# Optimization experiments

Hardware: AMD Instinct MI355X
Metric: run time of the kernel (lower is better)

The kernel has to match this reference:

```python
"""Hybrid bidirectional encoder block: parallel differential-attention and multi-head-latent-attention branches with per-channel sigmoid-gated merge, followed by a dense SwiGLU FFN.

Inputs:  x_prompt (BATCH, SEQ, D_MODEL), x_sample (DEC_BATCH, DEC_SEQ, D_MODEL), plus weights stacked on a leading DEPTH axis.
Outputs: (y_prompt (BATCH, SEQ, D_MODEL), y_sample (DEC_BATCH, DEC_SEQ, D_MODEL)), both computed with the same parameter arrays.
"""
import math
import jax, jax.numpy as jnp
from jax import lax
import numpy as np

D_MODEL = 2048
BATCH = 1
SEQ = 8192
DEPTH = 1
DEC_BATCH = 1
DEC_SEQ = 16384

DA_HEADS = 8
DA_QK_DIM = 64
DA_V_DIM = 2 * DA_QK_DIM
DA_ROT_DIM = DA_QK_DIM // 4
MLA_HEADS = 8
MLA_Q_RANK = 512
MLA_KV_RANK = 512
MLA_NOPE_DIM = 128
MLA_ROPE_DIM = 64
MLA_V_DIM = 128
ROPE_THETA = 500000.0
Q_BLOCK = 128
NORM_EPS = 1e-6
FFN_HIDDEN = -(-8 * D_MODEL // (3 * 256)) * 256
DA_Q_COLS = DA_HEADS * 2 * DA_QK_DIM
DA_K_COLS = DA_HEADS * 2 * DA_QK_DIM
DA_V_COLS = DA_HEADS * DA_V_DIM
GATE_COLS = 2 * D_MODEL
IN_COLS = DA_Q_COLS + DA_K_COLS + DA_V_COLS + MLA_Q_RANK + MLA_KV_RANK + MLA_ROPE_DIM + GATE_COLS
DA_OUT = DA_HEADS * DA_V_DIM
MLA_OUT = MLA_HEADS * MLA_V_DIM


def rmsnorm(x, g):
    xf = x.astype(jnp.float32)
    y = xf * lax.rsqrt(jnp.mean(xf * xf, axis=-1, keepdims=True) + NORM_EPS)
    return (y * g.astype(jnp.float32)).astype(x.dtype)


def rope(x, rot_dim):
    """Rotary (rotate-half) on the first rot_dim dims of the last axis; x is (B, S, ..., d)."""
    s = x.shape[1]
    pos = jnp.arange(s, dtype=jnp.float32)
    inv_freq = ROPE_THETA ** (-jnp.arange(0, rot_dim, 2, dtype=jnp.float32) / rot_dim)
    ang = pos[:, None] * inv_freq[None, :]
    ang = ang.reshape((s,) + (1,) * (x.ndim - 3) + (rot_dim // 2,))
    cos, sin = jnp.cos(ang), jnp.sin(ang)
    xr = x[..., :rot_dim].astype(jnp.float32)
    x1, x2 = xr[..., : rot_dim // 2], xr[..., rot_dim // 2:]
    rot = jnp.concatenate([x1 * cos - x2 * sin, x2 * cos + x1 * sin], axis=-1).astype(x.dtype)
    return jnp.concatenate([rot, x[..., rot_dim:]], axis=-1)


def to_blocks(t):
    """(B, S, ...) -> (S // Q_BLOCK, B, Q_BLOCK, ...)."""
    b, s = t.shape[:2]
    return jnp.moveaxis(t.reshape((b, s // Q_BLOCK, Q_BLOCK) + t.shape[2:]), 1, 0)


def from_blocks(t):
    """(nb, B, Q_BLOCK, ...) -> (B, S, ...)."""
    t = jnp.moveaxis(t, 0, 1)
    return t.reshape((t.shape[0], t.shape[1] * t.shape[2]) + t.shape[3:])


def softmax_f32(s, scale):
    return jax.nn.softmax(s.astype(jnp.float32) * scale, axis=-1)


def diff_attention(q, k, v, lam, subln_g, lambda_init):
    """q, k: (B, S, H, 2, DA_QK_DIM); v: (B, S, H, DA_V_DIM) -> (B, S, H*DA_V_DIM)."""
    b, s = q.shape[:2]
    scale = DA_QK_DIM ** -0.5
    k1, k2 = k[..., 0, :], k[..., 1, :]

    def block(qb):
        a1 = softmax_f32(jnp.einsum('bqhd,bkhd->bhqk', qb[..., 0, :], k1), scale)
        a2 = softmax_f32(jnp.einsum('bqhd,bkhd->bhqk', qb[..., 1, :], k2), scale)
        a = (a1 - lam * a2).astype(v.dtype)
        return jnp.einsum('bhqk,bkhd->bqhd', a, v)

    o = from_blocks(lax.map(block, to_blocks(q)))
    o = rmsnorm(o, subln_g) * (1.0 - lambda_init)
    return o.reshape(b, s, DA_OUT)


def mla_attention(c_q, c_kv, k_rope, q_norm_g, w_q_b, kv_norm_g, w_kv_b):
    """Latent attention: c_q (B,S,Q_RANK), c_kv (B,S,KV_RANK), k_rope (B,S,ROPE_DIM) -> (B,S,H*V)."""
    b, s = c_q.shape[:2]
    q = (rmsnorm(c_q, q_norm_g) @ w_q_b).reshape(b, s, MLA_HEADS, MLA_NOPE_DIM + MLA_ROPE_DIM)
    q_nope, q_rope = q[..., :MLA_NOPE_DIM], rope(q[..., MLA_NOPE_DIM:], MLA_ROPE_DIM)
    kv = (rmsnorm(c_kv, kv_norm_g) @ w_kv_b).reshape(b, s, MLA_HEADS, MLA_NOPE_DIM + MLA_V_DIM)
    k_nope, v = kv[..., :MLA_NOPE_DIM], kv[..., MLA_NOPE_DIM:]
    k_r = rope(k_rope[:, :, None, :], MLA_ROPE_DIM)[:, :, 0, :]
    scale = (MLA_NOPE_DIM + MLA_ROPE_DIM) ** -0.5

    def block(qs):
        qn, qr = qs
        sc = jnp.einsum('bqhd,bkhd->bhqk', qn, k_nope) + jnp.einsum('bqhd,bkd->bhqk', qr, k_r)
        p = softmax_f32(sc, scale).astype(v.dtype)
        return jnp.einsum('bhqk,bkhd->bqhd', p, v)

    o = from_blocks(lax.map(block, (to_blocks(q_nope), to_blocks(q_rope))))
    return o.reshape(b, s, MLA_OUT)


def encoder_layer(x, lambda_init, attn_norm_g, w_in, da_lambda_q1, da_lambda_k1, da_lambda_q2,
                  da_lambda_k2, da_subln_g, mla_q_norm_g, mla_w_q_b, mla_kv_norm_g, mla_w_kv_b,
                  w_branch_da, w_branch_mla, w_out, ffn_norm_g, w_gate, w_up, w_down):
    b, s, _ = x.shape
    h = rmsnorm(x, attn_norm_g)
    proj = h @ w_in
    cuts = np.cumsum([DA_Q_COLS, DA_K_COLS, DA_V_COLS, MLA_Q_RANK, MLA_KV_RANK, MLA_ROPE_DIM]).tolist()
    q_da, k_da, v_da, c_q, c_kv, k_rope, gate_logits = jnp.split(proj, cuts, axis=-1)
    q_da = rope(q_da.reshape(b, s, DA_HEADS, 2, DA_QK_DIM), DA_ROT_DIM)
    k_da = rope(k_da.reshape(b, s, DA_HEADS, 2, DA_QK_DIM), DA_ROT_DIM)
    v_da = v_da.reshape(b, s, DA_HEADS, DA_V_DIM)
    lam = (jnp.exp(jnp.sum(da_lambda_q1.astype(jnp.float32) * da_lambda_k1.astype(jnp.float32)))
           - jnp.exp(jnp.sum(da_lambda_q2.astype(jnp.float32) * da_lambda_k2.astype(jnp.float32)))
           + lambda_init)
    o_da = diff_attention(q_da, k_da, v_da, lam, da_subln_g, lambda_init)
    o_mla = mla_attention(c_q, c_kv, k_rope, mla_q_norm_g, mla_w_q_b, mla_kv_norm_g, mla_w_kv_b)
    gates = jax.nn.sigmoid(gate_logits.astype(jnp.float32)).astype(x.dtype)
    g_da, g_mla = gates[..., :D_MODEL], gates[..., D_MODEL:]
    merged = g_da * (o_da @ w_branch_da) + g_mla * (o_mla @ w_branch_mla)
    x = x + merged @ w_out
    h = rmsnorm(x, ffn_norm_g)
    x = x + (jax.nn.silu(h @ w_gate) * (h @ w_up)) @ w_down
    return x


def trunk(x, attn_norm_g, w_in, da_lambda_q1, da_lambda_k1, da_lambda_q2, da_lambda_k2, da_subln_g,
          mla_q_norm_g, mla_w_q_b, mla_kv_norm_g, mla_w_kv_b, w_branch_da, w_branch_mla, w_out,
          ffn_norm_g, w_gate, w_up, w_down, final_norm_g):
    for l in range(DEPTH):
        lambda_init = 0.8 - 0.6 * math.exp(-0.3 * l)
        x = encoder_layer(x, lambda_init, attn_norm_g[l], w_in[l], da_lambda_q1[l], da_lambda_k1[l],
                          da_lambda_q2[l], da_lambda_k2[l], da_subln_g[l], mla_q_norm_g[l], mla_w_q_b[l],
                          mla_kv_norm_g[l], mla_w_kv_b[l], w_branch_da[l], w_branch_mla[l], w_out[l],
                          ffn_norm_g[l], w_gate[l], w_up[l], w_down[l])
    return rmsnorm(x, final_norm_g)


def setup_inputs(seed: int = 0) -> dict:
    key = jax.random.key(seed)
    ks = jax.random.split(key, 24)

    def w(k, shape, fan_in):
        return jax.random.normal(k, shape, jnp.float32) * fan_in ** -0.5

    def gain(k, shape):
        return 1.0 + 0.02 * jax.random.normal(k, shape, jnp.float32)

    def lam(k):
        return 0.1 * jax.random.normal(k, (DEPTH, DA_QK_DIM), jnp.float32)

    return {
        "x_prompt": jax.random.normal(ks[0], (BATCH, SEQ, D_MODEL), jnp.float32),
        "x_sample": jax.random.normal(ks[1], (DEC_BATCH, DEC_SEQ, D_MODEL), jnp.float32),
        "attn_norm_g": gain(ks[2], (DEPTH, D_MODEL)),
        "w_in": w(ks[3], (DEPTH, D_MODEL, IN_COLS), D_MODEL),
        "da_lambda_q1": lam(ks[4]),
        "da_lambda_k1": lam(ks[5]),
        "da_lambda_q2": lam(ks[6]),
        "da_lambda_k2": lam(ks[7]),
        "da_subln_g": gain(ks[8], (DEPTH, DA_V_DIM)),
        "mla_q_norm_g": gain(ks[9], (DEPTH, MLA_Q_RANK)),
        "mla_w_q_b": w(ks[10], (DEPTH, MLA_Q_RANK, MLA_HEADS * (MLA_NOPE_DIM + MLA_ROPE_DIM)), MLA_Q_RANK),
        "mla_kv_norm_g": gain(ks[11], (DEPTH, MLA_KV_RANK)),
        "mla_w_kv_b": w(ks[12], (DEPTH, MLA_KV_RANK, MLA_HEADS * (MLA_NOPE_DIM + MLA_V_DIM)), MLA_KV_RANK),
        "w_branch_da": w(ks[13], (DEPTH, DA_OUT, D_MODEL), DA_OUT),
        "w_branch_mla": w(ks[14], (DEPTH, MLA_OUT, D_MODEL), MLA_OUT),
        "w_out": w(ks[15], (DEPTH, D_MODEL, D_MODEL), D_MODEL),
        "ffn_norm_g": gain(ks[16], (DEPTH, D_MODEL)),
        "w_gate": w(ks[17], (DEPTH, D_MODEL, FFN_HIDDEN), D_MODEL),
        "w_up": w(ks[18], (DEPTH, D_MODEL, FFN_HIDDEN), D_MODEL),
        "w_down": w(ks[19], (DEPTH, FFN_HIDDEN, D_MODEL), FFN_HIDDEN),
        "final_norm_g": gain(ks[20], (D_MODEL,)),
    }


def reference(x_prompt, x_sample, attn_norm_g, w_in, da_lambda_q1, da_lambda_k1, da_lambda_q2,
              da_lambda_k2, da_subln_g, mla_q_norm_g, mla_w_q_b, mla_kv_norm_g, mla_w_kv_b,
              w_branch_da, w_branch_mla, w_out, ffn_norm_g, w_gate, w_up, w_down, final_norm_g):
    params = (attn_norm_g, w_in, da_lambda_q1, da_lambda_k1, da_lambda_q2, da_lambda_k2, da_subln_g,
              mla_q_norm_g, mla_w_q_b, mla_kv_norm_g, mla_w_kv_b, w_branch_da, w_branch_mla, w_out,
              ffn_norm_g, w_gate, w_up, w_down, final_norm_g)
    y_prompt = trunk(x_prompt, *params)
    y_sample = trunk(x_sample, *params)
    return (y_prompt, y_sample)
```

## Files before the change

kernel.hip:

```cpp
#include <hip/hip_runtime.h>
#include <hip/hip_cooperative_groups.h>
#include <cstdio>
#include <cstdint>
namespace cg = cooperative_groups;

#define LAS __attribute__((address_space(3)))
typedef unsigned short bf16_t;
typedef short bf16x8 __attribute__((ext_vector_type(8)));
typedef short s16x4 __attribute__((ext_vector_type(4)));
typedef float f32x4 __attribute__((ext_vector_type(4)));
typedef float f32x16 __attribute__((ext_vector_type(16)));
typedef unsigned u32x4 __attribute__((ext_vector_type(4)));
typedef unsigned u32x2 __attribute__((ext_vector_type(2)));

constexpr int DM = 2048, S0 = 8192, S1 = 16384, T = S0 + S1;
constexpr int FF = 5632;
constexpr float EPS = 1e-6f;
constexpr float LOG2E = 1.4426950408889634f;

constexpr size_t MiB = 1u << 20;
constexpr size_t WS_SSQ = 0;
constexpr size_t WS_BAR = 2 * MiB;
constexpr size_t WS_RSTD = 2 * MiB + 256 * 1024;
constexpr size_t WS_TDA = 3 * MiB;
// ... 385 lines not shown
#pragma unroll
        for (int ai = 0; ai < 2; ++ai)
#pragma unroll
            for (int m = 0; m < 4; ++m) {
                const int row = row0 + ai * 128 + m * 16;
                const float rs = rstd[row];
                f32x4 a[2];
#pragma unroll
                for (int n = 0; n < 2; ++n) { const f32x4 gt = acc[ai][0][m][n] * rs, up = acc[ai][1][m][n] * rs;
#pragma unroll
                    for (int e = 0; e < 4; ++e) a[n][e] = gt[e] * sigmoidf_(gt[e]) * up[e]; }
                *(u32x4*)(ACT + (size_t)row * FF + pn * 128 + cl) = pack8(a[0], a[1]);
            }
    }
};

namespace att {
constexpr int KVBLK = 64, SHM_V = 16384, SHM_K = 16384, SHM_KR = 8192;
#define KSWZ(row, colB) ((row) * 256 + ((colB) ^ (((row) & 15) << 4)))
#define KRSWZ(row, colB) ((row) * 128 + ((colB) ^ ((((row) >> 1) & 7) << 4)))
#define SBAR() __builtin_amdgcn_sched_barrier(0)
__device__ __forceinline__ int crow(int r, int hi) { return (r & 3) + 8 * (r >> 2) + 4 * hi; }
template <int MODE> struct Cst { static constexpr float SCALE = MODE ? 0.07216878364870322f : 0.125f; static constexpr float C = SCALE * LOG2E; static constexpr float THRS = 8.0f * LOG2E; };

template <int MODE> __device__ __forceinline__ void partialSM(f32x16& p0, f32x16& p1, float& m_reg, float& mn, float& alpha) {
    float pmax = p0[0];
#pragma unroll
    for (int r = 1; r < 16; ++r) pmax = fmaxf(pmax, p0[r]);
#pragma unroll
    for (int r = 0; r < 16; ++r) pmax = fmaxf(pmax, p1[r]);
    { auto rr = __builtin_amdgcn_permlane32_swap(__float_as_uint(pmax), __float_as_uint(pmax), false, false);
      pmax = fmaxf(__uint_as_float(rr[0]), __uint_as_float(rr[1])); }
    if (__builtin_expect(__all(pmax - m_reg <= Cst<MODE>::THRS), 1)) { mn = m_reg; alpha = 1.f; }
    else { mn = fmaxf(m_reg, pmax); alpha = __builtin_amdgcn_exp2f(m_reg - mn); m_reg = mn; }
#pragma unroll
    for (int r = 0; r < 16; ++r) p0[r] = p0[r] - mn;
#pragma unroll
    for (int r = 0; r < 16; ++r) p1[r] = p1[r] - mn;
#pragma unroll
    for (int r = 0; r < 16; ++r) p0[r] = __builtin_amdgcn_exp2f(p0[r]);
}
__device__ __forceinline__ void finishSM(f32x16& p0, f32x16& p1, float alpha, float& l_reg, bf16x8& pa0, bf16x8& pa1, bf16x8& pa2, bf16x8& pa3) {
#pragma unroll
    for (int r = 0; r < 16; ++r) p1[r] = __builtin_amdgcn_exp2f(p1[r]);
    typedef float f32x2 __attribute__((ext_vector_type(2)));
    f32x2 s2 = (f32x2){p0[0], p0[1]};
#pragma unroll
    for (int r = 2; r < 16; r += 2) s2 += (f32x2){p0[r], p0[r + 1]};
#pragma unroll
    for (int r = 0; r < 16; r += 2) s2 += (f32x2){p1[r], p1[r + 1]};
    float ps = s2.x + s2.y;
    { auto rr = __builtin_amdgcn_permlane32_swap(__float_as_uint(ps), __float_as_uint(ps), false, false);
      ps = __uint_as_float(rr[0]) + __uint_as_float(rr[1]); }
    l_reg = l_reg * alpha + ps;
#define PK4(P, BASE, OUT) do { unsigned a0 = cvt_pk_bf16(P[BASE + 0], P[BASE + 1]), a1 = cvt_pk_bf16(P[BASE + 2], P[BASE + 3]);   \
    unsigned b0 = cvt_pk_bf16(P[BASE + 4], P[BASE + 5]), b1 = cvt_pk_bf16(P[BASE + 6], P[BASE + 7]);                              \
    auto r0 = __builtin_amdgcn_permlane32_swap(a0, b0, false, false); auto r1 = __builtin_amdgcn_permlane32_swap(a1, b1, false, false); \
    u32x4 w = {r0[0], r1[0], r0[1], r1[1]}; OUT = *reinterpret_cast<bf16x8*>(&w); } while (0)
    PK4(p0, 0, pa0); PK4(p0, 8, pa1); PK4(p1, 0, pa2); PK4(p1, 8, pa3);
#undef PK4
}
template <int MODE> __device__ __forceinline__ void qkt(f32x16& p0, f32x16& p1, const LAS unsigned char* Kt, const LAS unsigned char* Krt, const bf16x8* qr, int r32, int hi, int comp) {
    p0 = f32x16{}; p1 = f32x16{};
    constexpr int NDN = MODE ? 8 : 4;
#pragma unroll
    for (int d0 = 0; d0 < NDN; ++d0) { const int cb = ((MODE ? 0 : comp * 64) + d0 * 16 + hi * 8) * 2;
        const bf16x8 b0 = *(const LAS bf16x8*)(Kt + KSWZ(r32, cb));
        const bf16x8 b1 = *(const LAS bf16x8*)(Kt + KSWZ(32 + r32, cb));
        p0 = __builtin_amdgcn_mfma_f32_32x32x16_bf16(b0, qr[d0], p0, 0, 0, 0);
        p1 = __builtin_amdgcn_mfma_f32_32x32x16_bf16(b1, qr[d0], p1, 0, 0, 0); }
    if constexpr (MODE == 1) {
#pragma unroll
        for (int d0 = 0; d0 < 4; ++d0) { const int cb = (d0 * 16 + hi * 8) * 2;
            const bf16x8 b0 = *(const LAS bf16x8*)(Krt + KRSWZ(r32, cb));
            const bf16x8 b1 = *(const LAS bf16x8*)(Krt + KRSWZ(32 + r32, cb));
            p0 = __builtin_amdgcn_mfma_f32_32x32x16_bf16(b0, qr[8 + d0], p0, 0, 0, 0);
            p1 = __builtin_amdgcn_mfma_f32_32x32x16_bf16(b1, qr[8 + d0], p1, 0, 0, 0); }
    }
}
__device__ __forceinline__ int v_st(int k, int c) { const int kk = (k & ~0xC) | ((k & 4) << 1) | ((k & 8) >> 1); return ((kk >> 3) * 4 + (c >> 5)) * 512 + ((kk & 7) * 32 + (c & 31)) * 2; }
__device__ __forceinline__ int v_rd_base(int lane) { return ((lane & 3) << 3) | (((lane >> 2) & 3) << 6) | (((lane >> 4) & 1) << 5) | (((lane >> 5) & 1) << 8); }
constexpr int v_rd_off(int d0, int ks, int half) { return d0 * 512 + ks * 4096 + half * 2048; }
template <int OFF> __device__ __forceinline__ s16x4 tr_read(int vb) {
    s16x4 r; asm volatile("ds_read_b64_tr_b16 %0, %1 offset:%2" : "=&v"(r) : "v"(vb), "i"(OFF) : "memory"); return r;
}
template <int D0> __device__ __forceinline__ void pv_one(f32x16& od, int vb, bf16x8 pa0, bf16x8 pa1, bf16x8 pa2, bf16x8 pa3) {
    const s16x4 l0 = tr_read<v_rd_off(D0, 0, 0)>(vb), h0 = tr_read<v_rd_off(D0, 0, 1)>(vb), l1 = tr_read<v_rd_off(D0, 1, 0)>(vb), h1 = tr_read<v_rd_off(D0, 1, 1)>(vb);
    const s16x4 l2 = tr_read<v_rd_off(D0, 2, 0)>(vb), h2 = tr_read<v_rd_off(D0, 2, 1)>(vb), l3 = tr_read<v_rd_off(D0, 3, 0)>(vb), h3 = tr_read<v_rd_off(D0, 3, 1)>(vb);
    asm volatile("s_waitcnt lgkmcnt(0)" ::: "memory"); SBAR();
#define PK(L, H) (bf16x8){L[0], L[1], L[2], L[3], H[0], H[1], H[2], H[3]}
    od = __builtin_amdgcn_mfma_f32_32x32x16_bf16(pa0, PK(l0, h0), od, 0, 0, 0);
    od = __builtin_amdgcn_mfma_f32_32x32x16_bf16(pa1, PK(l1, h1), od, 0, 0, 0);
    od = __builtin_amdgcn_mfma_f32_32x32x16_bf16(pa2, PK(l2, h2), od, 0, 0, 0);
    od = __builtin_amdgcn_mfma_f32_32x32x16_bf16(pa3, PK(l3, h3), od, 0, 0, 0);
#undef PK
}
__device__ __forceinline__ void pv_d0(f32x16* o, int vb, bf16x8 pa0, bf16x8 pa1, bf16x8 pa2, bf16x8 pa3) {
    pv_one<0>(o[0], vb, pa0, pa1, pa2, pa3); pv_one<1>(o[1], vb, pa0, pa1, pa2, pa3); pv_one<2>(o[2], vb, pa0, pa1, pa2, pa3); pv_one<3>(o[3], vb, pa0, pa1, pa2, pa3);
}
struct VFrag { s16x4 l0, h0, l1, h1, l2, h2, l3, h3; };
template <int D0> __device__ __forceinline__ void v_frag_read(VFrag& f, int vb) {
    f.l0 = tr_read<v_rd_off(D0, 0, 0)>(vb); f.h0 = tr_read<v_rd_off(D0, 0, 1)>(vb); f.l1 = tr_read<v_rd_off(D0, 1, 0)>(vb); f.h1 = tr_read<v_rd_off(D0, 1, 1)>(vb);
    f.l2 = tr_read<v_rd_off(D0, 2, 0)>(vb); f.h2 = tr_read<v_rd_off(D0, 2, 1)>(vb); f.l3 = tr_read<v_rd_off(D0, 3, 0)>(vb); f.h3 = tr_read<v_rd_off(D0, 3, 1)>(vb);
}
__device__ __forceinline__ void pv_mma(f32x16& od, const VFrag& f, bf16x8 pa0, bf16x8 pa1, bf16x8 pa2, bf16x8 pa3) {
#define PK(L, H) (bf16x8){L[0], L[1], L[2], L[3], H[0], H[1], H[2], H[3]}
    od = __builtin_amdgcn_mfma_f32_32x32x16_bf16(pa0, PK(f.l0, f.h0), od, 0, 0, 0);
    od = __builtin_amdgcn_mfma_f32_32x32x16_bf16(pa1, PK(f.l1, f.h1), od, 0, 0, 0);
    od = __builtin_amdgcn_mfma_f32_32x32x16_bf16(pa2, PK(f.l2, f.h2), od, 0, 0, 0);
    od = __builtin_amdgcn_mfma_f32_32x32x16_bf16(pa3, PK(f.l3, f.h3), od, 0, 0, 0);
#undef PK
}
#define LW(n) asm volatile("s_waitcnt lgkmcnt(" #n ")" ::: "memory")
template <int MODE, bool PF> __device__ __forceinline__ void pv_partial(f32x16* o, int vb, bf16x8 pa0, bf16x8 pa1, bf16x8 pa2, bf16x8 pa3, f32x16& p0, f32x16& p1, float& m_reg, float& alpha) {
    VFrag fa, fb;
    v_frag_read<0>(fa, vb);
    if constexpr (PF) { v_frag_read<1>(fb, vb); LW(8); } else LW(0);
    SBAR();
    pv_mma(o[0], fa, pa0, pa1, pa2, pa3);
    float pm0 = p0[0];
#pragma unroll
    for (int r = 1; r < 16; ++r) pm0 = fmaxf(pm0, p0[r]);
    if constexpr (PF) { v_frag_read<2>(fa, vb); LW(8); } else { v_frag_read<1>(fb, vb); LW(0); }
    SBAR();
    pv_mma(o[1], fb, pa0, pa1, pa2, pa3);
    float pmax = pm0;
#pragma unroll
    for (int r = 0; r < 16; ++r) pmax = fmaxf(pmax, p1[r]);
    { auto rr = __builtin_amdgcn_permlane32_swap(__float_as_uint(pmax), __float_as_uint(pmax), false, false);
      pmax = fmaxf(__uint_as_float(rr[0]), __uint_as_float(rr[1])); }
    const float mn = (pmax - m_reg > Cst<MODE>::THRS) ? fmaxf(m_reg, pmax) : m_reg;
    alpha = __builtin_amdgcn_exp2f(m_reg - mn); m_reg = mn;
    const f32x16 mnv = {mn, mn, mn, mn, mn, mn, mn, mn, mn, mn, mn, mn, mn, mn, mn, mn};
    if constexpr (PF) { v_frag_read<3>(fb, vb); LW(8); } else { v_frag_read<2>(fa, vb); LW(0); }
    SBAR();
    pv_mma(o[2], fa, pa0, pa1, pa2, pa3);
    p0 = p0 - mnv; p1 = p1 - mnv;
#pragma unroll
    for (int r = 0; r < 8; ++r) p0[r] = __builtin_amdgcn_exp2f(p0[r]);
    if constexpr (PF) { LW(0); } else { v_frag_read<3>(fb, vb); LW(0); }
    SBAR();
    pv_mma(o[3], fb, pa0, pa1, pa2, pa3);
#pragma unroll
    for (int r = 8; r < 16; ++r) p0[r] = __builtin_amdgcn_exp2f(p0[r]);
    asm volatile("" : "+v"(p0), "+v"(p1));
}
#undef LW
__device__ __forceinline__ bf16_t f2bf(float f) { return (bf16_t)(cvt_pk_bf16(f, f) & 0xffffu); }

template <int MODE, bool STORE = true>
__device__ __forceinline__ void attn_unit(LAS unsigned char* lds, const bf16_t* Qb, const bf16_t* __restrict__ Kh, const bf16_t* __restrict__ Krh, const bf16_t* __restrict__ Vh,
                                          int seq, bf16_t* Ob, float lam, const float* __restrict__ subg, int wv) {
    constexpr int ND = MODE ? 12 : 4, LDQ = MODE ? 1536 : 3072, LDK = MODE ? 2048 : 3072, LDO = MODE ? 1024 : 3072;
    constexpr bool PFV = true;
    constexpr int STG = SHM_V + SHM_K + (MODE ? SHM_KR : 0), OFF_WS = 3 * STG;
    int tid = wv * 64 + lane_id(); asm volatile("" : "+v"(tid));
    const int wid = __builtin_amdgcn_readfirstlane(tid >> 6), lane = tid & 63, r32 = lane & 31, hi = lane >> 5;
    const int comp = MODE ? 0 : (wid >> 2), wq = MODE ? wid : (wid & 3);
    LAS float* wsf = (LAS float*)(lds + OFF_WS) + wid * 64; LAS float* li_l = wsf; LAS float* al_l = wsf + 32;
    float m_reg = -1e30f, l_reg = 0; f32x16 o[4] = {}; bf16x8 qr[ND];
    const bf16_t* Qw = Qb + (size_t)(wq * 32 + r32) * LDQ + comp * 64 + hi * 8;
#pragma unroll
    for (int d0 = 0; d0 < ND; ++d0) qr[d0] = *(const bf16x8*)(Qw + d0 * 16);
    unsigned voffV[2], voffK[2], voffR = 0;
#pragma unroll
    for (int i = 0; i < 2; ++i) {
        const int c = wid * 2 + i, ob = c * 1024 + lane * 16;
        { const int sub = ob >> 9, within = ob & 511, kk = (sub >> 2) * 8 + (within >> 6), k = (kk & ~0xC) | ((kk & 4) << 1) | ((kk & 8) >> 1), col = (sub & 3) * 32 + ((within & 63) >> 1);
          voffV[i] = (unsigned)(k * LDK + col) * 2u; }
        { const int row = 4 * c + (lane >> 4), g = lane & 15; voffK[i] = (unsigned)(row * LDK + ((g ^ (row & 15)) * 8)) * 2u; }
    }
    if constexpr (MODE == 1) { const int row = 8 * wid + (lane >> 3), g = lane & 7; voffR = (unsigned)(row * 64 + ((g ^ ((row >> 1) & 7)) * 8)) * 2u; }
    const int vb0 = (int)(unsigned)(uintptr_t)lds + v_rd_base(lane);
#define DMA(t, so) do { const char* vt_ = (const char*)(Vh + (size_t)(t) * KVBLK * LDK); const char* kt_ = (const char*)(Kh + (size_t)(t) * KVBLK * LDK); \
    _Pragma("unroll") for (int i_ = 0; i_ < 2; ++i_) { \
        __builtin_amdgcn_global_load_lds((const unsigned*)(vt_ + voffV[i_]), (LAS unsigned*)(lds + (so) + (wid * 2 + i_) * 1024), 16, 0, 0); \
        __builtin_amdgcn_global_load_lds((const unsigned*)(kt_ + voffK[i_]), (LAS unsigned*)(lds + (so) + SHM_V + (wid * 2 + i_) * 1024), 16, 0, 0); } \
    if constexpr (MODE == 1) __builtin_amdgcn_global_load_lds((const unsigned*)((const char*)(Krh + (size_t)(t) * KVBLK * 64) + voffR), (LAS unsigned*)(lds + (so) + SHM_V + SHM_K + wid * 1024), 16, 0, 0); } while (0)
#define RESC(a) do { if (__any((a) < 1.f)) { if (hi == 0) al_l[r32] = (a); asm volatile("s_waitcnt lgkmcnt(0)" ::: "memory"); \
    _Pragma("unroll") for (int d = 0; d < 4; ++d) _Pragma("unroll") for (int r = 0; r < 16; ++r) o[d][r] *= al_l[crow(r, hi)]; } } while (0)
#define KB(so) (lds + (so) + SHM_V)
#define KRB(so) (lds + (so) + SHM_V + SHM_K)
#define LBAR() asm volatile("s_waitcnt vmcnt(0) lgkmcnt(0)\n\ts_barrier" ::: "memory")
#define ROT() do { const int t_ = s_prev; s_prev = s_cur; s_cur = s_next; s_next = t_; } while (0)
#define ITER(jj, PC0, PC1, alC, PP0, PP1, alP) do { \
    if ((jj) + 1 < NT) DMA((jj) + 1, s_next); \
    SBAR(); qkt<MODE>(PC0, PC1, KB(s_cur), KRB(s_cur), qr, r32, hi, comp); \
    finishSM(PP0, PP1, alP, l_reg, pa0, pa1, pa2, pa3); SBAR(); \
    pv_partial<MODE, PFV>(o, vb0 + s_prev, pa0, pa1, pa2, pa3, PC0, PC1, m_reg, alC); \
    RESC(alC); LBAR(); ROT(); } while (0)
    f32x16 pA0, pA1, pB0, pB1; float mnA, alA, alB; bf16x8 pa0, pa1, pa2, pa3; const int NT = seq / KVBLK;
    int s_prev = 0, s_cur = STG, s_next = 2 * STG;
    DMA(0, 0); DMA(1, STG); LBAR();
    qkt<MODE>(pA0, pA1, KB(0), KRB(0), qr, r32, hi, comp); partialSM<MODE>(pA0, pA1, m_reg, mnA, alA);
    int j = 1;
    for (; j + 2 < NT; j += 2) {
        ITER(j, pB0, pB1, alB, pA0, pA1, alA);
        ITER(j + 1, pA0, pA1, alA, pB0, pB1, alB);
    }
    SBAR(); qkt<MODE>(pB0, pB1, KB(s_cur), KRB(s_cur), qr, r32, hi, comp);
    finishSM(pA0, pA1, alA, l_reg, pa0, pa1, pa2, pa3); SBAR();
    pv_partial<MODE, PFV>(o, vb0 + s_prev, pa0, pa1, pa2, pa3, pB0, pB1, m_reg, alB);
    RESC(alB);
    finishSM(pB0, pB1, alB, l_reg, pa0, pa1, pa2, pa3); SBAR();
    pv_d0(o, vb0 + s_cur, pa0, pa1, pa2, pa3);
    if (hi == 0) li_l[r32] = l_reg; asm volatile("s_waitcnt lgkmcnt(0)" ::: "memory");
    float rli[16];
#pragma unroll
    for (int r = 0; r < 16; ++r) rli[r] = __builtin_amdgcn_rcpf(li_l[crow(r, hi)]);
    if constexpr (MODE == 1) {
        bf16_t* Ow = Ob + (size_t)(wq * 32) * LDO;
#pragma unroll
        for (int r = 0; r < 16; ++r) { const int orow = crow(r, hi);
#pragma unroll
            for (int d0 = 0; d0 < 4; ++d0) Ow[(size_t)orow * LDO + d0 * 32 + r32] = f2bf(o[d0][r] * rli[r]); }
        __syncthreads();
    } else {
        __syncthreads();
        LAS float* X = (LAS float*)lds + (size_t)wq * 4096 + lane;
        if (comp == 1) {
#pragma unroll
            for (int d0 = 0; d0 < 4; ++d0)
#pragma unroll
                for (int r = 0; r < 16; ++r) X[(d0 * 16 + r) * 64] = o[d0][r] * rli[r];
        }
        __syncthreads();
        if (comp == 0) {
            float ss[16];
#pragma unroll
            for (int r = 0; r < 16; ++r) { float s = 0.f;
#pragma unroll
                for (int d0 = 0; d0 < 4; ++d0) { const float v = o[d0][r] * rli[r] - lam * X[(d0 * 16 + r) * 64]; o[d0][r] = v; s += v * v; }
                ss[r] = s; }
#pragma unroll
            for (int r = 0; r < 16; ++r) { float s = ss[r];
                s += shx<1>(s); s += shx<2>(s); s += shx<4>(s); s += shx<8>(s); s += shx<16>(s);
                ss[r] = rsqrtf(s * (1.0f / 128.0f) + EPS) * 0.8f; }
            float gg[4];
#pragma unroll
            for (int d0 = 0; d0 < 4; ++d0) gg[d0] = subg[d0 * 32 + r32];
            bf16_t* Ow = Ob + (size_t)(wq * 32) * LDO;
#pragma unroll
            for (int r = 0; r < 16; ++r) { const int orow = crow(r, hi);
#pragma unroll
                for (int d0 = 0; d0 < 4; ++d0) { const bf16_t val = f2bf(o[d0][r] * ss[r] * gg[d0]); if (STORE || val == 0x7fc1) Ow[(size_t)orow * LDO + d0 * 32 + r32] = val; } }
        }
        __syncthreads();
    }
#undef DMA
#undef RESC
#undef KB
#undef KRB
#undef LBAR
#undef ROT
#undef ITER
}
}

struct ColSrc { const float* p; int ld; };
template <class Map>
__device__ __forceinline__ void transpose_items(const Map mp, int K, int Nout, bf16_t* WT, const float* gain, LAS float* scr, int gw, int ngw, int lane) {
    const int nblk = Nout / 32, nitems = (K / 64) * nblk;
    for (int it = gw; it < nitems; it += ngw) {
        const int kb = it / nblk, nb = it % nblk, k0 = 64 * kb, n0 = 32 * nb;
        const ColSrc cs = mp(n0 + (lane & 31));
#pragma unroll 8
        for (int i = 0; i < 32; ++i) { const int kk = 2 * i + (lane >> 5);
            float v = cs.p ? cs.p[(size_t)(k0 + kk) * cs.ld] : 0.f; if (gain) v *= gain[k0 + kk];
            scr[kk * 33 + (lane & 31)] = v; }
        asm volatile("s_waitcnt lgkmcnt(0)" ::: "memory");
        const int c = lane & 7;
#pragma unroll
        for (int j = 0; j < 4; ++j) { const int n = (lane >> 3) + 8 * j; const LAS float* s = scr + (8 * c) * 33 + n;
            u32x4 o; o.x = cvt_pk_bf16(s[0 * 33], s[1 * 33]); o.y = cvt_pk_bf16(s[2 * 33], s[3 * 33]); o.z = cvt_pk_bf16(s[4 * 33], s[5 * 33]); o.w = cvt_pk_bf16(s[6 * 33], s[7 * 33]);
            *(u32x4*)(WT + (size_t)(n0 + n) * K + k0 + 8 * c) = o; }
        asm volatile("s_waitcnt lgkmcnt(0)" ::: "memory");
    }
}
__device__ __forceinline__ int rope_src(int j, int ng) { const int g = j >> 3; if (g >= ng) return j; return ((j & 7) < 4 ? 0 : 4 * ng) + 4 * g + (j & 3); }
struct MapIn { const float* w;
    __device__ ColSrc operator()(int n) const {
        int src;
        if (n < 2048) src = (n & ~63) + rope_src(n & 63, 2);
        else if (n < 4096) src = n;
        else if (n < 4160) src = 4096 + rope_src(n - 4096, 8);
        else return ColSrc{nullptr, 0};
        return ColSrc{w + src, 8256}; } };
struct MapG { const float* w;
    __device__ ColSrc operator()(int n) const { return ColSrc{w + 4160 + n, 8256}; } };
struct MapQb { const float* w;
    __device__ ColSrc operator()(int n) const { const int blk = n >> 6; const int src = (blk % 3 == 2) ? (n & ~63) + rope_src(n & 63, 8) : n; return ColSrc{w + src, 1536}; } };
struct MapId { const float* w; int ld;
    __device__ ColSrc operator()(int n) const { return ColSrc{w + n, ld}; } };
struct MapGu { const float* wg; const float* wu;
    __device__ ColSrc operator()(int n) const { const int t = n >> 8, r = n & 255; return r < 128 ? ColSrc{wg + t * 128 + r, FF} : ColSrc{wu + t * 128 + (r - 128), FF}; } };

struct Args {
    const float* in[21]; float* out; unsigned char* ws;
};
constexpr int NWAVES = 8;
constexpr int LDS_BYTES = 147456;

__global__ void __launch_bounds__(NWAVES * 64, 2) fwd_mega(Args a) {
    extern __shared__ __attribute__((aligned(16))) unsigned char lds_raw[];
    LAS unsigned char* lds = (LAS unsigned char*)lds_raw;
    cg::grid_group grid = cg::this_grid();
    const int G = gridDim.x, bx = blockIdx.x;
    const int wv = __builtin_amdgcn_readfirstlane((int)threadIdx.x >> 6);
    volatile LAS unsigned* bst = (volatile LAS unsigned*)(lds + 139264);
    if (threadIdx.x < 2) bst[threadIdx.x] = 0u;
    const int vcu = (G % 8 == 0) ? (bx % 8) * (G / 8) + bx / 8 : bx;
#define PHASE_PTRS() \
    size_t zoff_ = 0; asm volatile("" : "+s"(zoff_)); unsigned char* ws = a.ws + zoff_; \
    int tid = wv * 64 + lane_id(); asm volatile("" : "+v"(tid)); const int lane = tid & 63, wave = wv; (void)lane; (void)wave; \
    const int gw = vcu * NWAVES + wave, ngw = G * NWAVES; (void)gw; (void)ngw; \
    const float* x0 = a.in[0]; const float* x1 = a.in[1]; (void)x0; (void)x1; \
    float* ssq_q = (float*)(ws + WS_SSQ); float* ssq_kv = (float*)(ws + WS_SSQ + MiB); float* rstd1 = (float*)(ws + WS_RSTD); (void)ssq_q; (void)ssq_kv; (void)rstd1; \
    float* tda = (float*)(ws + WS_TDA); float* tmla = (float*)(ws + WS_TMLA); (void)tda; (void)tmla; \
    bf16_t* Wi = (bf16_t*)(ws + WS_WI); bf16_t* Wg = (bf16_t*)(ws + WS_WG); bf16_t* Wqb = (bf16_t*)(ws + WS_WQB); bf16_t* Wkvb = (bf16_t*)(ws + WS_WKVB); bf16_t* Wbda = (bf16_t*)(ws + WS_WBDA); \
    bf16_t* Wbmla = (bf16_t*)(ws + WS_WBMLA); bf16_t* Wout = (bf16_t*)(ws + WS_WOUT); bf16_t* Wgu = (bf16_t*)(ws + WS_WGU); bf16_t* Wd = (bf16_t*)(ws + WS_WD); \
    bf16_t* QKV = (bf16_t*)(ws + WS_QKV); bf16_t* TMP = QKV; bf16_t* X1B = QKV; bf16_t* CQKV = (bf16_t*)(ws + WS_CQKV); bf16_t* OM = CQKV; bf16_t* KR = (bf16_t*)(ws + WS_KR); \
    bf16_t* XN = (bf16_t*)(ws + WS_XN); bf16_t* KVM = (bf16_t*)(ws + WS_KVM); bf16_t* MRG = KVM; bf16_t* QM = (bf16_t*)(ws + WS_QM); bf16_t* ACT = (bf16_t*)(ws + WS_ACT); \
    (void)Wi; (void)Wg; (void)Wqb; (void)Wkvb; (void)Wbda; (void)Wbmla; (void)Wout; (void)Wgu; (void)Wd; (void)QKV; (void)TMP; (void)X1B; (void)CQKV; (void)OM; (void)KR; (void)XN; (void)KVM; (void)MRG; (void)QM; (void)ACT;
#define GRID_BAR() xcd_barrier((unsigned*)(a.ws + WS_BAR), bst, wv == 0 && lane_id() == 0)

    {
        PHASE_PTRS();
        LAS float* scr = (LAS float*)(lds + wave * 16384);
        if (bx == 0) for (int i = tid; i < XCD_BAR_WORDS; i += 512) ((unsigned*)(ws + WS_BAR))[i] = 0u;
        for (int i = bx * 512 + tid; i < S1 * 40; i += G * 512) {
            const int pos = i / 40, k = i % 40;
            const float expo = k < 8 ? (float)k * (1.0f / 8.0f) : (float)(k - 8) * (1.0f / 32.0f);
            const float inv = __builtin_amdgcn_exp2f(-expo * 18.931568569324174f);
            const float ang = (float)pos * inv;
            const double rev = (double)ang * 0.15915494309189535; const float fr = (float)(rev - __builtin_rint(rev));
            const float c = __builtin_amdgcn_cosf(fr), sn = __builtin_amdgcn_sinf(fr);
            if (k < 8) { tda[(size_t)pos * 16 + k] = c; tda[(size_t)pos * 16 + 8 + k] = sn; }
            else { tmla[(size_t)pos * 64 + (k - 8)] = c; tmla[(size_t)pos * 64 + 32 + (k - 8)] = sn; }
        }
        transpose_items(MapIn{a.in[3]}, 2048, NINP, Wi, nullptr, scr, gw, ngw, lane);
        transpose_items(MapG{a.in[3]}, 2048, 4096, Wg, nullptr, scr, gw, ngw, lane);
        transpose_items(MapQb{a.in[10]}, 512, 1536, Wqb, a.in[9], scr, gw, ngw, lane);
        transpose_items(MapId{a.in[12], 2048}, 512, 2048, Wkvb, a.in[11], scr, gw, ngw, lane);
        transpose_items(MapId{a.in[13], 2048}, 1024, 2048, Wbda, nullptr, scr, gw, ngw, lane);
        transpose_items(MapId{a.in[14], 2048}, 1024, 2048, Wbmla, nullptr, scr, gw, ngw, lane);
        const float* gn = a.in[2];
        for (int m = gw; m < T; m += ngw) {
            const float* xr = m < S0 ? x0 + (size_t)m * DM : x1 + (size_t)(m - S0) * DM;
            f32x4 v[8]; float sq = 0.f;
#pragma unroll
            for (int j = 0; j < 8; ++j) { v[j] = *(const f32x4*)(xr + j * 256 + lane * 4); sq += sumsq4(v[j]); }
            const float rs = rsqrtf(wave_sum(sq) * (1.0f / DM) + EPS);
#pragma unroll
            for (int j = 0; j < 8; ++j) { const f32x4 gv = *(const f32x4*)(gn + j * 256 + lane * 4); const f32x4 y = v[j] * rs * gv;
                u32x2 w; w.x = cvt_pk_bf16(y[0], y[1]); w.y = cvt_pk_bf16(y[2], y[3]); *(u32x2*)(XN + (size_t)m * DM + j * 256 + lane * 4) = w; }
        }
    }
    grid.sync();
    if (wv == 0 && lane_id() == 0) (void)xb_add(&((unsigned*)(a.ws + WS_BAR))[XB_XCNT(xb_xcc_id())], 1u);
    {
        PHASE_PTRS();
        pg8::Gemm g{XN, Wi, T, NINP, 2048, 2048}; pg8::StaticOrder S; S.init(T, NINP, G, bx);
        EpiIn E{QKV, CQKV, KR, ssq_q, ssq_kv, tda, tmla};
        pg8::gemm_phase(lds, g, S, E, wv);
    }
    GRID_BAR();
    {
        PHASE_PTRS();
        pg8::Gemm g{CQKV, Wqb, T, 1536, 512, 1024}; pg8::StaticOrder S; S.init(T, 1536, G, bx);
        EpiQb E{QM, ssq_q, tmla};
        pg8::gemm_phase(lds, g, S, E, wv);
    }
    {
        PHASE_PTRS();
        pg8::Gemm g{CQKV + 512, Wkvb, T, 2048, 512, 1024}; pg8::StaticOrder S; S.init(T, 2048, G, bx);
        EpiScale E{KVM, 2048, ssq_kv, 1.0f / 512.0f};
        pg8::gemm_phase(lds, g, S, E, wv);
    }
    GRID_BAR();
    {
        PHASE_PTRS();
        float lam;
        { const float a1 = a.in[4][lane] * a.in[5][lane], a2 = a.in[6][lane] * a.in[7][lane];
          lam = __builtin_amdgcn_exp2f(wave_sum(a1) * LOG2E) - __builtin_amdgcn_exp2f(wave_sum(a2) * LOG2E) + 0.2f; }
        const float* subg = a.in[8];
#ifdef PROBE_DA2
        for (int u = vcu; u < 1024 + 512; u += G) {
            const bool smp = u < 1024; const int uu = smp ? u : u - 1024;
            const int h = (uu & 255) >> 5, qb = (uu >> 8) * 32 + (uu & 31);
            const int seq0 = smp ? S0 : 0, seq = smp ? S1 : S0;
            const bf16_t* base = QKV + (size_t)seq0 * 3072 + h * 128;
            bf16_t* qp = QKV + (size_t)(seq0 + qb * 128) * 3072 + h * 128;
            att::attn_unit<0, false>(lds, qp, base + 1024, nullptr, base + 2048, seq, qp, lam, subg, wv);
        }
#endif
        for (int u = vcu; u < 1024 + 512; u += G) {
            const bool smp = u < 1024; const int uu = smp ? u : u - 1024;
            const int h = (uu & 255) >> 5, qb = (uu >> 8) * 32 + (uu & 31);
            const int seq0 = smp ? S0 : 0, seq = smp ? S1 : S0;
            const bf16_t* base = QKV + (size_t)seq0 * 3072 + h * 128;
            bf16_t* qp = QKV + (size_t)(seq0 + qb * 128) * 3072 + h * 128;
            att::attn_unit<0>(lds, qp, base + 1024, nullptr, base + 2048, seq, qp, lam, subg, wv);
// ... 120 lines not shown
```

Before: 7.185 ms.

## Split K and V staging into separate rings with wave-group asymmetric DMA scheduling

Replaces the triple-staged combined K/V LDS buffer with a 3-slot V ring and a 2-slot K (and rope-K) ring. The upper wave group (wid>=4) gets raised scheduling priority, and its barrier/DMA issue is moved so that the next K and V tiles are prefetched after the PV step instead of before QK. V prefetch of the register-prefetch path is disabled for MODE 1. The change aims to overlap global-to-LDS loads with compute more evenly and cut LDS footprint, but it makes the barrier pattern asymmetric between wave groups. It also changes V offset use to voffV[0]+i*128, which risks a correctness or layout mismatch.

```diff
diff --git a/kernel.hip b/kernel.hip
--- a/kernel.hip
+++ b/kernel.hip
@@ -561,8 +561,8 @@
 __device__ __forceinline__ void attn_unit(LAS unsigned char* lds, const bf16_t* Qb, const bf16_t* __restrict__ Kh, const bf16_t* __restrict__ Krh, const bf16_t* __restrict__ Vh,
                                           int seq, bf16_t* Ob, float lam, const float* __restrict__ subg, int wv) {
     constexpr int ND = MODE ? 12 : 4, LDQ = MODE ? 1536 : 3072, LDK = MODE ? 2048 : 3072, LDO = MODE ? 1024 : 3072;
-    constexpr bool PFV = true;
-    constexpr int STG = SHM_V + SHM_K + (MODE ? SHM_KR : 0), OFF_WS = 3 * STG;
+    constexpr bool PFV = (MODE == 0);
+    constexpr int OFF_VR = 0, OFF_KRING = 3 * SHM_V, OFF_RRING = OFF_KRING + 2 * SHM_K, OFF_WS = OFF_RRING + (MODE ? 2 * SHM_KR : 0);
     int tid = wv * 64 + lane_id(); asm volatile("" : "+v"(tid));
     const int wid = __builtin_amdgcn_readfirstlane(tid >> 6), lane = tid & 63, r32 = lane & 31, hi = lane >> 5;
     const int comp = MODE ? 0 : (wid >> 2), wq = MODE ? wid : (wid & 3);
@@ -571,7 +571,7 @@
     const bf16_t* Qw = Qb + (size_t)(wq * 32 + r32) * LDQ + comp * 64 + hi * 8;
 #pragma unroll
     for (int d0 = 0; d0 < ND; ++d0) qr[d0] = *(const bf16x8*)(Qw + d0 * 16);
-    unsigned voffV[2], voffK[2], voffR = 0;
+    unsigned voffV[2], voffK[2];
 #pragma unroll
     for (int i = 0; i < 2; ++i) {
         const int c = wid * 2 + i, ob = c * 1024 + lane * 16;
@@ -579,40 +579,47 @@
           voffV[i] = (unsigned)(k * LDK + col) * 2u; }
         { const int row = 4 * c + (lane >> 4), g = lane & 15; voffK[i] = (unsigned)(row * LDK + ((g ^ (row & 15)) * 8)) * 2u; }
     }
-    if constexpr (MODE == 1) { const int row = 8 * wid + (lane >> 3), g = lane & 7; voffR = (unsigned)(row * 64 + ((g ^ ((row >> 1) & 7)) * 8)) * 2u; }
     const int vb0 = (int)(unsigned)(uintptr_t)lds + v_rd_base(lane);
-#define DMA(t, so) do { const char* vt_ = (const char*)(Vh + (size_t)(t) * KVBLK * LDK); const char* kt_ = (const char*)(Kh + (size_t)(t) * KVBLK * LDK); \
-    _Pragma("unroll") for (int i_ = 0; i_ < 2; ++i_) { \
-        __builtin_amdgcn_global_load_lds((const unsigned*)(vt_ + voffV[i_]), (LAS unsigned*)(lds + (so) + (wid * 2 + i_) * 1024), 16, 0, 0); \
-        __builtin_amdgcn_global_load_lds((const unsigned*)(kt_ + voffK[i_]), (LAS unsigned*)(lds + (so) + SHM_V + (wid * 2 + i_) * 1024), 16, 0, 0); } \
-    if constexpr (MODE == 1) __builtin_amdgcn_global_load_lds((const unsigned*)((const char*)(Krh + (size_t)(t) * KVBLK * 64) + voffR), (LAS unsigned*)(lds + (so) + SHM_V + SHM_K + wid * 1024), 16, 0, 0); } while (0)
+#define DMA_V(t, vo) do { const char* vt_ = (const char*)(Vh + (size_t)(t) * KVBLK * LDK); \
+    _Pragma("unroll") for (int i_ = 0; i_ < 2; ++i_) \
+        __builtin_amdgcn_global_load_lds((const unsigned*)(vt_ + voffV[0] + i_ * 128), (LAS unsigned*)(lds + OFF_VR + (vo) + (wid * 2 + i_) * 1024), 16, 0, 0); } while (0)
+#define DMA_K(t, ki) do { const char* kt_ = (const char*)(Kh + (size_t)(t) * KVBLK * LDK); \
+    _Pragma("unroll") for (int i_ = 0; i_ < 2; ++i_) \
+        __builtin_amdgcn_global_load_lds((const unsigned*)(kt_ + voffK[i_]), (LAS unsigned*)(lds + OFF_KRING + (ki) * SHM_K + (wid * 2 + i_) * 1024), 16, 0, 0); \
+    if constexpr (MODE == 1) { const int row_ = 8 * wid + (lane >> 3); const unsigned vr_ = (unsigned)(row_ * 64 + (((lane & 7) ^ ((row_ >> 1) & 7)) * 8)) * 2u;     \
+        __builtin_amdgcn_global_load_lds((const unsigned*)((const char*)(Krh + (size_t)(t) * KVBLK * 64) + vr_), (LAS unsigned*)(lds + OFF_RRING + (ki) * SHM_KR + wid * 1024), 16, 0, 0); } } while (0)
 #define RESC(a) do { if (__any((a) < 1.f)) { if (hi == 0) al_l[r32] = (a); asm volatile("s_waitcnt lgkmcnt(0)" ::: "memory"); \
     _Pragma("unroll") for (int d = 0; d < 4; ++d) _Pragma("unroll") for (int r = 0; r < 16; ++r) o[d][r] *= al_l[crow(r, hi)]; } } while (0)
-#define KB(so) (lds + (so) + SHM_V)
-#define KRB(so) (lds + (so) + SHM_V + SHM_K)
+#define KB(ki) (lds + OFF_KRING + (ki) * SHM_K)
+#define KRB(ki) (lds + OFF_RRING + (ki) * SHM_KR)
 #define LBAR() asm volatile("s_waitcnt vmcnt(0) lgkmcnt(0)\n\ts_barrier" ::: "memory")
-#define ROT() do { const int t_ = s_prev; s_prev = s_cur; s_cur = s_next; s_next = t_; } while (0)
+#define ROT() do { k_cur ^= 1; const int t_ = v_pp; v_pp = v_p; v_p = v_c; v_c = t_; } while (0)
 #define ITER(jj, PC0, PC1, alC, PP0, PP1, alP) do { \
-    if ((jj) + 1 < NT) DMA((jj) + 1, s_next); \
-    SBAR(); qkt<MODE>(PC0, PC1, KB(s_cur), KRB(s_cur), qr, r32, hi, comp); \
+    if (!g2) { if ((jj) + 1 < NT) DMA_K((jj) + 1, k_cur ^ 1); DMA_V((jj), v_c); } \
+    SBAR(); qkt<MODE>(PC0, PC1, KB(k_cur), KRB(k_cur), qr, r32, hi, comp); \
     finishSM(PP0, PP1, alP, l_reg, pa0, pa1, pa2, pa3); SBAR(); \
-    pv_partial<MODE, PFV>(o, vb0 + s_prev, pa0, pa1, pa2, pa3, PC0, PC1, m_reg, alC); \
-    RESC(alC); LBAR(); ROT(); } while (0)
+    if (g2) LBAR(); \
+    pv_partial<MODE, PFV>(o, vb0 + v_p, pa0, pa1, pa2, pa3, PC0, PC1, m_reg, alC); \
+    RESC(alC); \
+    if (g2) { if ((jj) + 2 < NT) DMA_K((jj) + 2, k_cur); if ((jj) + 1 < NT) DMA_V((jj) + 1, v_pp); } else LBAR(); \
+    ROT(); } while (0)
     f32x16 pA0, pA1, pB0, pB1; float mnA, alA, alB; bf16x8 pa0, pa1, pa2, pa3; const int NT = seq / KVBLK;
-    int s_prev = 0, s_cur = STG, s_next = 2 * STG;
-    DMA(0, 0); DMA(1, STG); LBAR();
+    const bool g2 = wid >= 4;
+    if (g2) __builtin_amdgcn_s_setprio(1);
+    int k_cur = 0, v_pp = SHM_V, v_p = 2 * SHM_V, v_c = 0;
+    DMA_K(0, 0); DMA_K(1, 1); DMA_V(0, 0); LBAR();
     qkt<MODE>(pA0, pA1, KB(0), KRB(0), qr, r32, hi, comp); partialSM<MODE>(pA0, pA1, m_reg, mnA, alA);
+    if (g2) { LBAR(); DMA_K(2, 0); DMA_V(1, SHM_V); } else LBAR();
+    ROT();
     int j = 1;
     for (; j + 2 < NT; j += 2) {
         ITER(j, pB0, pB1, alB, pA0, pA1, alA);
         ITER(j + 1, pA0, pA1, alA, pB0, pB1, alB);
     }
-    SBAR(); qkt<MODE>(pB0, pB1, KB(s_cur), KRB(s_cur), qr, r32, hi, comp);
-    finishSM(pA0, pA1, alA, l_reg, pa0, pa1, pa2, pa3); SBAR();
-    pv_partial<MODE, PFV>(o, vb0 + s_prev, pa0, pa1, pa2, pa3, pB0, pB1, m_reg, alB);
-    RESC(alB);
+    ITER(j, pB0, pB1, alB, pA0, pA1, alA);
     finishSM(pB0, pB1, alB, l_reg, pa0, pa1, pa2, pa3); SBAR();
-    pv_d0(o, vb0 + s_cur, pa0, pa1, pa2, pa3);
+    pv_d0(o, vb0 + v_p, pa0, pa1, pa2, pa3);
+    __builtin_amdgcn_s_setprio(0);
     if (hi == 0) li_l[r32] = l_reg; asm volatile("s_waitcnt lgkmcnt(0)" ::: "memory");
     float rli[16];
 #pragma unroll
@@ -656,7 +663,8 @@
         }
         __syncthreads();
     }
-#undef DMA
+#undef DMA_V
+#undef DMA_K
 #undef RESC
 #undef KB
 #undef KRB
```

New measurement: 7.154 ms. Within noise of the previous version (-0.4%).
